# Kernel tuning notes

Measured on AMD Instinct MI355X. Metric: run time of the kernel, lower is better.

The kernel has to match this reference:

```python
"""Hybrid bidirectional encoder trunk: 4 interleaved layers (chunked gMLP spatial gating, windowed GQA with sinks + ALiBi, grouped 2-D Fourier mixing, chunked gMLP), each followed by a depthwise-conv gated FFN, all modulated adaLN-style by a per-sequence conditioning vector. Two request groups are run through the same parameter arrays.

Inputs: x_prompt (BATCH, SEQ, D_MODEL), x_sample (DEC_BATCH, DEC_SEQ, D_MODEL), c_prompt (BATCH, D_MODEL), c_sample (DEC_BATCH, D_MODEL), weights.
Outputs: (y_prompt (BATCH, SEQ, D_MODEL), y_sample (DEC_BATCH, DEC_SEQ, D_MODEL)).
"""
import jax, jax.numpy as jnp
from jax import lax

D_MODEL = 1024
BATCH = 2
SEQ = 8192
DEPTH = 4
DEC_BATCH = 1
DEC_SEQ = 16384

N_MIXERS = 3
N_LAYERS_A = (DEPTH + 2) // 3
N_LAYERS_B = (DEPTH + 1) // 3
N_LAYERS_C = DEPTH // 3
CHUNK = 128
A_WIDTH = D_MODEL
A_GROUPS = 8
A_HEAD = A_WIDTH // A_GROUPS
B_HEADS = 16
B_KV_HEADS = 4
B_HEAD_DIM = 64
B_Q_PER_KV = B_HEADS // B_KV_HEADS
WINDOW = 128
BLOCK = 128
C_WIDTH = D_MODEL
C_GROUPS = 8
C_GROUP_DIM = C_WIDTH // C_GROUPS
FF_DIM = 2816
CONV_WIDTH = 3
EPS = 1e-6
NEG_INF = -1e30


def rmsnorm(x, g):
    xf = x.astype(jnp.float32)
    y = xf * lax.rsqrt(jnp.mean(xf * xf, axis=-1, keepdims=True) + EPS)
    return y.astype(x.dtype) * g


def alibi_slopes():
    return jnp.exp2(-8.0 * jnp.arange(1, B_HEADS + 1, dtype=jnp.float32) / B_HEADS)


def gmlp_chunk_mixer(h, w_in, g_v, w_s, b_s, w_out):
    b, s, _ = h.shape
    uv = jax.nn.gelu(h @ w_in, approximate=False)
    u, v = jnp.split(uv, 2, axis=-1)
    v = rmsnorm(v, g_v).reshape(b, s // CHUNK, CHUNK, A_GROUPS, A_HEAD)
    sv = jnp.einsum("gts,bnsgd->bntgd", w_s, v) + b_s.T[None, None, :, :, None]
    return (u * sv.reshape(b, s, A_WIDTH)) @ w_out


def windowed_gqa_mixer(h, w_qkv, sinks, w_o):
    b, s, _ = h.shape
    nb = s // BLOCK
    qkv = h @ w_qkv
    q, k, v = jnp.split(qkv, [B_HEADS * B_HEAD_DIM, (B_HEADS + B_KV_HEADS) * B_HEAD_DIM], axis=-1)
    q = q.reshape(b, nb, BLOCK, B_KV_HEADS, B_Q_PER_KV, B_HEAD_DIM)

    def band(t):
        t = t.reshape(b, s, B_KV_HEADS, B_HEAD_DIM)
        tp = jnp.pad(t, ((0, 0), (BLOCK, BLOCK), (0, 0), (0, 0)))
        tp = tp.reshape(b, nb + 2, BLOCK, B_KV_HEADS, B_HEAD_DIM)
        return jnp.concatenate([tp[:, :-2], tp[:, 1:-1], tp[:, 2:]], axis=2)

    kb, vb = band(k), band(v)
    scores = jnp.einsum("bnqkgd,bnskd->bnkgqs", q, kb,
                        preferred_element_type=jnp.float32) * (B_HEAD_DIM ** -0.5)
    qpos = jnp.arange(nb)[:, None, None] * BLOCK + jnp.arange(BLOCK)[None, :, None]
    kpos = (jnp.arange(nb)[:, None, None] - 1) * BLOCK + jnp.arange(3 * BLOCK)[None, None, :]
    dist = jnp.abs(qpos - kpos)
    valid = (dist <= WINDOW) & (kpos >= 0) & (kpos < s)
    slopes = alibi_slopes().reshape(B_KV_HEADS, B_Q_PER_KV)
    alibi = -slopes[None, :, :, None, None] * dist.astype(jnp.float32)[:, None, None]
    scores = jnp.where(valid[None, :, None, None], scores + alibi[None], NEG_INF)
    sink = jnp.broadcast_to(
        sinks.astype(jnp.float32).reshape(B_KV_HEADS, B_Q_PER_KV)[None, None, :, :, None, None],
        scores.shape[:-1] + (1,))
    p = jax.nn.softmax(jnp.concatenate([scores, sink], axis=-1), axis=-1)[..., :-1]
    o = jnp.einsum("bnkgqs,bnskd->bnqkgd", p.astype(vb.dtype), vb)
    return o.reshape(b, s, B_HEADS * B_HEAD_DIM) @ w_o


def fourier_mixer(h, w_in, w_out):
    b, s, _ = h.shape
    z = (h @ w_in).reshape(b, s, C_GROUPS, C_GROUP_DIM).astype(jnp.float32)
    f = jnp.real(jnp.fft.fft2(z, axes=(1, 3), norm="ortho")).astype(h.dtype)
    return f.reshape(b, s, C_WIDTH) @ w_out


def conv_gated_ffn(h, w_up, w_conv, b_conv, w_down):
    s = h.shape[1]
    up = h @ w_up
    p = jnp.pad(up, ((0, 0), (1, 1), (0, 0)))
    up = p[:, :s] * w_conv[0] + p[:, 1:s + 1] * w_conv[1] + p[:, 2:] * w_conv[2] + b_conv
    a, g = jnp.split(up, 2, axis=-1)
    return (a * jax.nn.silu(g)) @ w_down


def trunk(x, c, w_ada, b_ada, norm_g, a_w_in, a_g_v, a_w_s, a_b_s, a_w_out,
          b_w_qkv, b_sinks, b_w_o, c_w_in, c_w_out,
          f_w_up, f_w_conv, f_b_conv, f_w_down, g_final):
    cs = jax.nn.silu(c)
    for i in range(DEPTH):
        mod = cs @ w_ada[i] + b_ada[i]
        sh1, sc1, gt1, sh2, sc2, gt2 = jnp.split(mod[:, None, :], 6, axis=-1)
        h = rmsnorm(x, norm_g[i, 0]) * (1 + sc1) + sh1
        kind, j = i % N_MIXERS, i // N_MIXERS
        if kind == 0:
            m = gmlp_chunk_mixer(h, a_w_in[j], a_g_v[j], a_w_s[j], a_b_s[j], a_w_out[j])
        elif kind == 1:
            m = windowed_gqa_mixer(h, b_w_qkv[j], b_sinks[j], b_w_o[j])
        else:
            m = fourier_mixer(h, c_w_in[j], c_w_out[j])
        x = x + gt1 * m
        h = rmsnorm(x, norm_g[i, 1]) * (1 + sc2) + sh2
        x = x + gt2 * conv_gated_ffn(h, f_w_up[i], f_w_conv[i], f_b_conv[i], f_w_down[i])
    return rmsnorm(x, g_final)


def setup_inputs(seed: int = 0) -> dict:
    key = jax.random.key(seed)
    ks = jax.random.split(key, 24)
    D = D_MODEL
    f32 = jnp.float32

    def nrm(k, shape, scale):
        return jax.random.normal(k, shape, f32) * scale

    qkv_w = (B_HEADS + 2 * B_KV_HEADS) * B_HEAD_DIM
    conv_center = jnp.zeros((CONV_WIDTH, 1), f32).at[1].set(1.0)
    return {
        "x_prompt": nrm(ks[0], (BATCH, SEQ, D), 1.0),
        "x_sample": nrm(ks[1], (DEC_BATCH, DEC_SEQ, D), 1.0),
        "c_prompt": nrm(ks[2], (BATCH, D), 1.0),
        "c_sample": nrm(ks[3], (DEC_BATCH, D), 1.0),
        "w_ada": nrm(ks[4], (DEPTH, D, 6 * D), 0.5 * D ** -0.5),
        "b_ada": nrm(ks[5], (DEPTH, 6 * D), 0.01),
        "norm_g": 1.0 + nrm(ks[6], (DEPTH, 2, D), 0.05),
        "a_w_in": nrm(ks[7], (N_LAYERS_A, D, 2 * A_WIDTH), D ** -0.5),
        "a_g_v": 1.0 + nrm(ks[8], (N_LAYERS_A, A_WIDTH), 0.05),
        "a_w_s": nrm(ks[9], (N_LAYERS_A, A_GROUPS, CHUNK, CHUNK), CHUNK ** -0.5),
        "a_b_s": 1.0 + nrm(ks[10], (N_LAYERS_A, A_GROUPS, CHUNK), 0.1),
        "a_w_out": nrm(ks[11], (N_LAYERS_A, A_WIDTH, D), A_WIDTH ** -0.5),
        "b_w_qkv": nrm(ks[12], (N_LAYERS_B, D, qkv_w), D ** -0.5),
        "b_sinks": nrm(ks[13], (N_LAYERS_B, B_HEADS), 0.5),
        "b_w_o": nrm(ks[14], (N_LAYERS_B, B_HEADS * B_HEAD_DIM, D), (B_HEADS * B_HEAD_DIM) ** -0.5),
        "c_w_in": nrm(ks[15], (N_LAYERS_C, D, C_WIDTH), D ** -0.5),
        "c_w_out": nrm(ks[16], (N_LAYERS_C, C_WIDTH, D), C_WIDTH ** -0.5),
        "f_w_up": nrm(ks[17], (DEPTH, D, 2 * FF_DIM), D ** -0.5),
        "f_w_conv": conv_center[None] + nrm(ks[18], (DEPTH, CONV_WIDTH, 2 * FF_DIM), 0.2),
        "f_b_conv": nrm(ks[19], (DEPTH, 2 * FF_DIM), 0.01),
        "f_w_down": nrm(ks[20], (DEPTH, FF_DIM, D), FF_DIM ** -0.5),
        "g_final": 1.0 + nrm(ks[21], (D,), 0.05),
    }


def reference(x_prompt, x_sample, c_prompt, c_sample, w_ada, b_ada, norm_g,
              a_w_in, a_g_v, a_w_s, a_b_s, a_w_out, b_w_qkv, b_sinks, b_w_o,
              c_w_in, c_w_out, f_w_up, f_w_conv, f_b_conv, f_w_down, g_final):
    y_prompt = trunk(x_prompt, c_prompt, w_ada, b_ada, norm_g, a_w_in, a_g_v, a_w_s, a_b_s,
                     a_w_out, b_w_qkv, b_sinks, b_w_o, c_w_in, c_w_out,
                     f_w_up, f_w_conv, f_b_conv, f_w_down, g_final)
    y_sample = trunk(x_sample, c_sample, w_ada, b_ada, norm_g, a_w_in, a_g_v, a_w_s, a_b_s,
                     a_w_out, b_w_qkv, b_sinks, b_w_o, c_w_in, c_w_out,
                     f_w_up, f_w_conv, f_b_conv, f_w_down, g_final)
    return (y_prompt, y_sample)
```

## Files before the change

kernel.hip:

```cpp
#include <hip/hip_runtime.h>
#include <hip/hip_cooperative_groups.h>
#include <cstdio>
namespace cg = cooperative_groups;

#define LAS __attribute__((address_space(3)))
typedef unsigned short bf16_t;
typedef short bf16x8 __attribute__((ext_vector_type(8)));
typedef short bf16x4 __attribute__((ext_vector_type(4)));
typedef float f32x4 __attribute__((ext_vector_type(4)));
typedef unsigned u32x4 __attribute__((ext_vector_type(4)));
typedef unsigned u32x2 __attribute__((ext_vector_type(2)));

constexpr int DM = 1024, MTOK = 32768, FFD = 2816, NUP = 5632, MODW = 6144;
constexpr float EPSN = 1e-6f;
constexpr int NTHR = 512;
constexpr int LDS_BYTES = 147456;

constexpr size_t al256(size_t x) { return (x + 255) & ~(size_t)255; }
constexpr size_t WS_SS = 0;
constexpr size_t SS_BYTES = (size_t)11 * MTOK * 4;
constexpr size_t WS_MOD = al256(WS_SS + SS_BYTES);
constexpr size_t WS_GS = al256(WS_MOD + (size_t)4 * 3 * MODW * 4);
constexpr size_t WS_BG1 = al256(WS_GS + (size_t)9 * 3 * DM * 4);
constexpr size_t WS_BUP = al256(WS_BG1 + (size_t)4 * 3 * 2048 * 4);
constexpr size_t WS_CW = al256(WS_BUP + (size_t)4 * 3 * NUP * 4);
constexpr size_t WS_TAB = al256(WS_CW + (size_t)4 * 4 * NUP * 4);
constexpr size_t TAB_CT64 = 0, TAB_ST64 = 8192, TAB_CT128 = 16384, TAB_ST128 = 16384 + 32768;
constexpr size_t WS_BAR = al256(WS_TAB + 81920);
constexpr size_t BAR_BYTES = 3456 * 4;
constexpr size_t WS_WF32 = al256(WS_BAR + BAR_BYTES);
constexpr size_t WS_WAIN = al256(WS_WF32 + (size_t)2048 * 1024 * 4);
constexpr size_t WS_WAOUT = al256(WS_WAIN + (size_t)2 * 2048 * 1024 * 2);
constexpr size_t WS_WQKV = al256(WS_WAOUT + (size_t)2 * 1024 * 1024 * 2);
constexpr size_t WS_WO = al256(WS_WQKV + (size_t)1536 * 1024 * 2);
constexpr size_t WS_WCIN = al256(WS_WO + (size_t)1024 * 1024 * 2);
// ... 99 lines not shown
            PG8_LDB(B1, 0, 1); PG8_STAGE(PG8_SB(0, 0), b2, voffB);
            PG8_BAR; PG8_WAIT_L(0); PG8_MMA(0, 1, At, B1); PG8_BAR;
            PG8_LDA(At, 0, 1); PG8_STAGE(PG8_SA(0, 0), a2, voffA);
            PG8_BAR; PG8_WAIT_L(0); PG8_MMA(1, 0, At, B0); PG8_BAR; PG8_SCHED;
            PG8_STAGE(PG8_SB(0, 1), b2 + hstepB, voffB);
            PG8_WAIT_V(6); PG8_BAR; PG8_MMA(1, 1, At, B1); PG8_BAR;
            PG8_LDB(B0, 1, 0); PG8_SCHED; PG8_LDA(At, 1, 0); PG8_STAGE(PG8_SA(0, 1), a2 + hstepA, voffA);
            PG8_WAIT_L(8); PG8_BAR; PG8_WAIT_L(0); PG8_MMA(0, 0, At, B0); PG8_BAR; PG8_SCHED;
            PG8_LDB(B1, 1, 1); PG8_STAGE(PG8_SB(1, 0), b3, voffB);
            PG8_BAR; PG8_WAIT_L(0); PG8_MMA(0, 1, At, B1); PG8_BAR;
            PG8_LDA(At, 1, 1); PG8_STAGE(PG8_SA(1, 0), a3, voffA);
            PG8_BAR; PG8_WAIT_L(0); PG8_MMA(1, 0, At, B0); PG8_BAR; PG8_SCHED;
            PG8_STAGE(PG8_SB(1, 1), b3 + hstepB, voffB);
            PG8_WAIT_V(6); PG8_BAR; PG8_MMA(1, 1, At, B1); PG8_BAR;
        }
        E(acc, cur, wr, wc, fr, fq);
        if (!has_next) break;
#pragma unroll
        for (int a = 0; a < 2; ++a)
#pragma unroll
            for (int b = 0; b < 2; ++b)
#pragma unroll
                for (int m = 0; m < 4; ++m)
#pragma unroll
                    for (int n = 0; n < 2; ++n) acc[a][b][m][n] = (f32x4){0.f, 0.f, 0.f, 0.f};
        cur = nxt; cA = nA; cB = nB; ++ui;
    }
    PG8_WAIT_V(0);
    if (wr == 0) PG8_BAR;
    PG8_BAR;
#undef PG8_SA
// ... 10 lines not shown

typedef float f32x2 __attribute__((ext_vector_type(2)));
__device__ __forceinline__ f32x2 gelu_pk(f32x2 v) {
    const f32x2 av = __builtin_elementwise_abs(v), d = av * 0.2316418882f + 1.0f;
    f32x2 t; t.x = __builtin_amdgcn_rcpf(d.x); t.y = __builtin_amdgcn_rcpf(d.y);
    f32x2 q = t * 0.5307027145f + (-0.7265760135f); q = q * t + 0.7107068705f; q = q * t + (-0.142248368f); q = q * t + 0.127414796f; q = q * t;
    const f32x2 s = (v * v) * (-0.72134752044f);
    f32x2 e; e.x = __builtin_amdgcn_exp2f(s.x); e.y = __builtin_amdgcn_exp2f(s.y);
    const f32x2 m = v * (q * e), r = v - m;
    f32x2 o; o.x = v.x < 0.f ? m.x : r.x; o.y = v.y < 0.f ? m.y : r.y; return o;
}
__device__ __forceinline__ f32x4 gelu4(f32x4 v) { f32x2 a = gelu_pk((f32x2){v[0], v[1]}), b = gelu_pk((f32x2){v[2], v[3]}); return (f32x4){a.x, a.y, b.x, b.y}; }

template <int ACT> struct EpiAct {
    static constexpr bool PERM = true;
    bf16_t* O; int ldc; const float* bias; int nb; const float* ssin; float* vss; int vcol0;
    __device__ __forceinline__ void operator()(const f32x4 (&acc)[2][2][4][2], const Unit& u, int wr, int wc, int fr, int fq) const {
        asm volatile("" : "+v"(fr), "+v"(fq));
        const int row0 = u.pm * BM + wr * 64 + fr, col0 = u.pn * BM + wc * 32 + 8 * fq;
        const int seq = seq_of_row(u.pm * BM);
        const float* bp = bias + (size_t)seq * nb + col0;
        f32x4 bv[2][2]; float rsv[2][4];
#pragma unroll
        for (int bj = 0; bj < 2; ++bj)
#pragma unroll
            for (int n = 0; n < 2; ++n) bv[bj][n] = *(const f32x4*)(bp + bj * HALF + 4 * n);
#pragma unroll
        for (int ai = 0; ai < 2; ++ai)
#pragma unroll
            for (int m = 0; m < 4; ++m) rsv[ai][m] = ssin[row0 + ai * HALF + m * 16];
#pragma unroll
        for (int ai = 0; ai < 2; ++ai)
#pragma unroll
            for (int m = 0; m < 4; ++m) rsv[ai][m] = __builtin_amdgcn_rsqf(rsv[ai][m] * (1.0f / DM) + EPSN);
        const bool dov = (ACT == 1) && (u.pn * BM >= vcol0);
#pragma unroll
        for (int ai = 0; ai < 2; ++ai)
#pragma unroll
            for (int m = 0; m < 4; ++m) {
                const int r = row0 + ai * HALF + m * 16;
                const float rs = rsv[ai][m];
                bf16_t* rowp = O + (size_t)r * ldc + col0; float s = 0.f;
#pragma unroll
                for (int bj = 0; bj < 2; ++bj) { f32x4 v0 = acc[ai][bj][m][0] * rs + bv[bj][0], v1 = acc[ai][bj][m][1] * rs + bv[bj][1];
                    if (ACT == 1) { v0 = gelu4(v0); v1 = gelu4(v1); s += (v0[0] * v0[0] + v0[1] * v0[1]) + (v0[2] * v0[2] + v0[3] * v0[3]) + (v1[0] * v1[0] + v1[1] * v1[1]) + (v1[2] * v1[2] + v1[3] * v1[3]); }
                    u32x4 w; w.x = cvt_pk_bf16_asm(v0[0], v0[1]); w.y = cvt_pk_bf16_asm(v0[2], v0[3]); w.z = cvt_pk_bf16_asm(v1[0], v1[1]); w.w = cvt_pk_bf16_asm(v1[2], v1[3]);
                    *(u32x4*)(rowp + bj * HALF) = w; }
                if (ACT == 1) { s += __shfl_xor(s, 16); s += __shfl_xor(s, 32); if (dov && fq == 0) (void)__hip_atomic_fetch_add(vss + r, s, __ATOMIC_RELAXED, __HIP_MEMORY_SCOPE_AGENT); }
            }
    }
};

struct EpiRes {
    static constexpr bool PERM = false;
    const float* base0; const float* base1; float* xout; const float* gate; const float* gs; bf16_t* xb; float* ssn;
    __device__ __forceinline__ void operator()(const f32x4 (&acc)[2][2][4][2], const Unit& u, int wr, int wc, int fr, int fq) const {
        asm volatile("" : "+v"(fr), "+v"(fq));
        const int row0 = u.pm * BM + wr * 64 + fr, col0 = u.pn * BM + wc * 32 + 4 * fq;
        const int seq = seq_of_row(u.pm * BM);
        const float* gp = gate + (size_t)seq * MODW + col0; const float* gsp = gs + (size_t)seq * DM + col0;
        f32x4 gv[2][2], gsv[2][2];
#pragma unroll
        for (int bj = 0; bj < 2; ++bj)
#pragma unroll
            for (int n = 0; n < 2; ++n) { gv[bj][n] = *(const f32x4*)(gp + bj * HALF + n * 16); gsv[bj][n] = *(const f32x4*)(gsp + bj * HALF + n * 16); }
        const float* bbase = (u.pm * BM < 16384 ? base0 + (size_t)row0 * DM : base1 + (size_t)(row0 - 16384) * DM) + col0;
        f32x4 xr[3][2][2];
#pragma unroll
        for (int g0 = 0; g0 < 2; ++g0) { const float* bp = bbase + (size_t)((g0 >> 2) * HALF + (g0 & 3) * 16) * DM;
#pragma unroll
            for (int bj = 0; bj < 2; ++bj)
#pragma unroll
                for (int n = 0; n < 2; ++n) xr[g0][bj][n] = *(const f32x4*)(bp + bj * HALF + n * 16); }
#pragma unroll
        for (int g8 = 0; g8 < 8; ++g8) { const int ai = g8 >> 2, m = g8 & 3;
            if (g8 < 6) { const int gn = g8 + 2; const float* bp = bbase + (size_t)((gn >> 2) * HALF + (gn & 3) * 16) * DM;
#pragma unroll
                for (int bj = 0; bj < 2; ++bj)
#pragma unroll
                    for (int n = 0; n < 2; ++n) xr[gn % 3][bj][n] = *(const f32x4*)(bp + bj * HALF + n * 16); }
            const int r = row0 + ai * HALF + m * 16;
            float* op = xout + (size_t)r * DM + col0; float s = 0.f;
#pragma unroll
            for (int bj = 0; bj < 2; ++bj)
#pragma unroll
                for (int n = 0; n < 2; ++n) { const f32x4 xn = xr[g8 % 3][bj][n] + gv[bj][n] * acc[ai][bj][m][n];
                    *(f32x4*)(op + bj * HALF + n * 16) = xn; s += (xn[0] * xn[0] + xn[1] * xn[1]) + (xn[2] * xn[2] + xn[3] * xn[3]);
                    if (xb) { const f32x4 h = xn * gsv[bj][n]; u32x2 w; w.x = cvt_pk_bf16_asm(h[0], h[1]); w.y = cvt_pk_bf16_asm(h[2], h[3]);
                        *(u32x2*)(xb + (size_t)r * DM + col0 + bj * HALF + n * 16) = w; } }
            s += __shfl_xor(s, 16); s += __shfl_xor(s, 32); if (fq == 0) (void)__hip_atomic_fetch_add(ssn + r, s, __ATOMIC_RELAXED, __HIP_MEMORY_SCOPE_AGENT);
        }
    }
};

struct EpiUp {
    static constexpr bool PERM = true;
    bf16_t* act; const float* bias; const float* cw; const float* ssin; float* edge;
    __device__ __forceinline__ void operator()(const f32x4 (&acc)[2][2][4][2], const Unit& u, int wr, int wc, int fr, int fq) const {
        asm volatile("" : "+v"(fr), "+v"(fq));
        const int row0 = u.pm * BM + wr * 64 + fr, colt = u.pn * BM + wc * 32 + 8 * fq;
        const int seq = seq_of_row(u.pm * BM);
        const float* biasp = bias + (size_t)seq * NUP + colt; const float* cwp = cw + colt;
        float rs[2][4];
#pragma unroll
        for (int ai = 0; ai < 2; ++ai)
#pragma unroll
            for (int m = 0; m < 4; ++m) rs[ai][m] = ssin[row0 + ai * HALF + m * 16];
#pragma unroll
        for (int ai = 0; ai < 2; ++ai)
#pragma unroll
            for (int m = 0; m < 4; ++m) rs[ai][m] = __builtin_amdgcn_rsqf(rs[ai][m] * (1.0f / DM) + EPSN);
        u32x2 keep[2][4];
#pragma unroll
        for (int n = 0; n < 2; ++n) {
            f32x4 prm[2][5];
#pragma unroll
            for (int bj = 0; bj < 2; ++bj) { const int co = bj * HALF + 4 * n;
                prm[bj][0] = *(const f32x4*)(biasp + co); prm[bj][1] = *(const f32x4*)(cwp + co); prm[bj][2] = *(const f32x4*)(cwp + NUP + co); prm[bj][3] = *(const f32x4*)(cwp + 2 * NUP + co); prm[bj][4] = *(const f32x4*)(cwp + 3 * NUP + co); }
#pragma unroll
            for (int ai = 0; ai < 2; ++ai) {
                float* ep = edge + (size_t)(u.pm * 4 + ai * 2 + wr) * 4 * NUP + colt;
                f32x4 SG[4];
#pragma unroll
                for (int bjr = 0; bjr < 2; ++bjr) { const int bj = 1 - bjr; const int co = bj * HALF + 4 * n;
                    f32x4 U[4];
#pragma unroll
                    for (int m = 0; m < 4; ++m) U[m] = acc[ai][bj][m][n] * rs[ai][m] + prm[bj][0];
                    if (fr < 2) *(f32x4*)(ep + (size_t)fr * NUP + co) = U[0];
                    if (fr >= 14) *(f32x4*)(ep + (size_t)(fr - 12) * NUP + co) = U[3];
#pragma unroll
                    for (int m = 0; m < 4; ++m) { const f32x4 sp = (fr == 15 && m > 0) ? U[m > 0 ? m - 1 : 0] : U[m]; const f32x4 sn = (fr == 0 && m < 3) ? U[m < 3 ? m + 1 : 3] : U[m];
                        f32x4 pv, nv;
#pragma unroll
                        for (int j = 0; j < 4; ++j) { pv[j] = __int_as_float(__builtin_amdgcn_update_dpp(0, __float_as_int(sp[j]), 0x121, 0xf, 0xf, false)); nv[j] = __int_as_float(__builtin_amdgcn_update_dpp(0, __float_as_int(sn[j]), 0x12F, 0xf, 0xf, false)); }
                        const f32x4 R = prm[bj][1] * pv + prm[bj][2] * U[m] + prm[bj][3] * nv + prm[bj][4];
                        if (bj == 1) {
#pragma unroll
                            for (int j = 0; j < 4; ++j) SG[m][j] = R[j] * __builtin_amdgcn_rcpf(1.0f + __expf(-R[j])); }
                        else { const int r = row0 + ai * HALF + m * 16; const bool skip = (m == 0 && fr == 0) || (m == 3 && fr == 15);
                            const f32x4 o = R * SG[m]; u32x2 w; w.x = cvt_pk_bf16_asm(o[0], o[1]); w.y = cvt_pk_bf16_asm(o[2], o[3]);
                            if (n == 0) keep[ai][m] = w;
                            else { u32x4 w4; w4.x = keep[ai][m].x; w4.y = keep[ai][m].y; w4.z = w.x; w4.w = w.y; if (!skip) *(u32x4*)(act + (size_t)r * FFD + u.pn * 128 + wc * 32 + 8 * fq) = w4; } } } } }
        }
    }
};
}

__device__ __forceinline__ float silu_f(float x) { return x / (1.0f + __expf(-x)); }

__device__ void mod_task(int wv, const Params& p, int tk, float* ldsf) {
    const int tid = otid(wv), i = tk / 48, cgp = tk % 48;
    float* csL = ldsf; float* red = ldsf + 3072;
    for (int idx = tid; idx < 3072; idx += NTHR) { const int seq = idx >> 10, k = idx & 1023; const float c = seq < 2 ? p.cp[seq * DM + k] : p.csm[k]; csL[idx] = silu_f(c); }
    __syncthreads();
    const int quad = tid & 31, ksl = tid >> 5;
    const float* W = p.w_ada + (size_t)i * DM * MODW + (size_t)ksl * 64 * MODW + 128 * cgp + 4 * quad;
    f32x4 a0 = {0, 0, 0, 0}, a1 = {0, 0, 0, 0}, a2 = {0, 0, 0, 0};
// ... 63 lines not shown
    for (int kk = 0; kk < 128; ++kk) { const f32x4 w = *(const f32x4*)(wp + (size_t)kk * ld); a0 += w * s0[kk]; a1 += w * s0[MODW + kk]; a2 += w * s0[2 * MODW + kk]; }
    float* rp = red + (ksl * 64 + quad) * 12;
    *(f32x4*)(rp) = a0; *(f32x4*)(rp + 4) = a1; *(f32x4*)(rp + 8) = a2;
    __syncthreads();
    for (int idx = tid; idx < 768; idx += NTHR) { const int q = idx & 63, e = idx >> 6; float s = 0.f;
        for (int k = 0; k < 8; ++k) s += red[(k * 64 + q) * 12 + e];
        bias[(size_t)(e >> 2) * nb + 256 * grp + 4 * q + (e & 3)] = s; }
    __syncthreads();
}

__device__ __forceinline__ f32x4 mfma16(bf16x8 a, bf16x8 b, f32x4 c) { return __builtin_amdgcn_mfma_f32_16x16x32_bf16(a, b, c, 0, 0, 0); }

__device__ void sg_phase(int wv, const Params& p, int jl, unsigned char* lds) {
    const int tid = otid(wv), lane = tid & 63, w = __builtin_amdgcn_readfirstlane(tid >> 6), lr = lane & 15, lq = lane >> 4;
    bf16_t* uv = (bf16_t*)(p.ws + WS_BIG1);
    const float* vss = (const float*)(p.ws + WS_SS) + (size_t)(9 + jl) * MTOK;
    constexpr int PW = 136;
    bf16_t* WsL = (bf16_t*)lds; bf16_t* VTL = WsL + 128 * PW; float* rsL = (float*)(VTL + 128 * PW);
    for (int unit = blockIdx.x; unit < 2048; unit += gridDim.x) {
        const int ch = unit >> 3, g = unit & 7, t0 = ch * 128;
        if (tid < 128) rsL[tid] = 1.0f / sqrtf(vss[t0 + tid] * (1.0f / DM) + EPSN);
        __syncthreads();
        const float* ws = p.a_w_s + ((size_t)jl * 8 + g) * 128 * 128;
#pragma unroll
        for (int ps = 0; ps < 8; ++ps) { const int idx = tid + ps * NTHR, t = idx >> 5, s4 = (idx & 31) * 4;
            const f32x4 wv = *(const f32x4*)(ws + t * 128 + s4); const f32x4 r4 = *(const f32x4*)(rsL + s4); const f32x4 x = wv * r4;
            u32x2 pk; pk.x = cvt_pk_bf16(x[0], x[1]); pk.y = cvt_pk_bf16(x[2], x[3]); *(u32x2*)(WsL + t * PW + s4) = pk; }
#pragma unroll
        for (int ps = 0; ps < 4; ++ps) { const int idx = tid + ps * NTHR, s = idx & 127, d8 = (idx >> 7) * 8;
            const bf16x8 v = *(const bf16x8*)(uv + (size_t)(t0 + s) * 2048 + 1024 + g * 128 + d8);
#pragma unroll
            for (int e = 0; e < 8; ++e) VTL[(d8 + e) * PW + s] = (bf16_t)v[e]; }
        __syncthreads();
        bf16x8 af[4];
#pragma unroll
        for (int kk = 0; kk < 4; ++kk) af[kk] = *(const bf16x8*)(WsL + (16 * w + lr) * PW + 32 * kk + 8 * lq);
// ... 236 lines not shown
    __syncthreads();
}

__global__ void __launch_bounds__(NTHR, 2) mega(Params p) {
    extern __shared__ __attribute__((aligned(16))) unsigned char lds[];
    cg::grid_group grid = cg::this_grid();
    const int G = gridDim.x, bid = blockIdx.x;
    const int wv = __builtin_amdgcn_readfirstlane(threadIdx.x >> 6);
    volatile LAS unsigned* xst = (volatile LAS unsigned*)((LAS unsigned char*)lds + (LDS_BYTES - 16));
    if (threadIdx.x == 0) { xst[0] = 0u; xst[1] = 0u; }
    __syncthreads();
    const XcdBarrier xbar = xcd_barrier_post((unsigned*)(p.ws + WS_BAR), xst);
    float* ldsf = (float*)lds;
#define WSPTRS \
    size_t wsoff_ = 0; asm volatile("" : "+s"(wsoff_)); unsigned char* ws = p.ws + wsoff_; \
    float* ssb = (float*)(ws + WS_SS); float* mod = (float*)(ws + WS_MOD); float* gsT = (float*)(ws + WS_GS); \
    float* biasG1 = (float*)(ws + WS_BG1); float* biasUP = (float*)(ws + WS_BUP); float* cwT = (float*)(ws + WS_CW); \
    bf16_t* xb = (bf16_t*)(ws + WS_XB); bf16_t* big1 = (bf16_t*)(ws + WS_BIG1); \
    bf16_t* wain = (bf16_t*)(ws + WS_WAIN); bf16_t* waout = (bf16_t*)(ws + WS_WAOUT); bf16_t* wqkv = (bf16_t*)(ws + WS_WQKV); bf16_t* wo = (bf16_t*)(ws + WS_WO); \
    bf16_t* wcin = (bf16_t*)(ws + WS_WCIN); bf16_t* wf = (bf16_t*)(ws + WS_WF); bf16_t* wup = (bf16_t*)(ws + WS_WUP); bf16_t* wdn = (bf16_t*)(ws + WS_WDN); \
    (void)ssb; (void)mod; (void)gsT; (void)biasG1; (void)biasUP; (void)cwT; (void)xb; (void)big1; (void)wain; (void)waout; (void)wqkv; (void)wo; (void)wcin; (void)wf; (void)wup; (void)wdn;
    {
    WSPTRS
    const int tid = otid(wv);
    for (int idx = bid * NTHR + tid; idx < 10 * MTOK / 4; idx += G * NTHR) *(f32x4*)(ssb + MTOK + 4 * (size_t)idx) = (f32x4){0.f, 0.f, 0.f, 0.f};
    if (bid < 192) mod_task(wv, p, bid, ldsf);
    { bf16_t* tab = (bf16_t*)(ws + WS_TAB);
        for (int idx = bid * NTHR + tid; idx < 4096 + 16384; idx += G * NTHR) {
            if (idx < 4096) { const int ka = idx >> 6, a = idx & 63; const float x = 2.0f * (float)((ka * a) & 63) / 64.0f; tab[TAB_CT64 / 2 + idx] = f2bf(cospif(x) * 0.125f); tab[TAB_ST64 / 2 + idx] = f2bf(sinpif(x) * 0.125f); }
            else { const int i2 = idx - 4096, ka = i2 >> 7, a = i2 & 127; const float x = 2.0f * (float)((ka * a) & 127) / 128.0f; tab[TAB_CT128 / 2 + i2] = f2bf(cospif(x) * 0.08838834764831845f); tab[TAB_ST128 / 2 + i2] = f2bf(sinpif(x) * 0.08838834764831845f); } } }
    if (bid >= G - 128) wf_task(wv, p, bid - (G - 128), ldsf);
    convert_matrix(wv, p.a_w_in, 1024, 2048, 2048, 0, wain, ldsf, 0);
    convert_matrix(wv, p.a_w_in + (size_t)1024 * 2048, 1024, 2048, 2048, 0, wain + (size_t)2048 * 1024, ldsf, 128);
    convert_matrix(wv, p.a_w_out, 1024, 1024, 1024, 0, waout, ldsf, 0);
    convert_matrix(wv, p.a_w_out + (size_t)1024 * 1024, 1024, 1024, 1024, 0, waout + (size_t)1024 * 1024, ldsf, 64);
    convert_matrix(wv, p.b_w_qkv, 1024, 1536, 1536, 0, wqkv, ldsf, 128);
    convert_matrix(wv, p.b_w_o, 1024, 1024, 1024, 0, wo, ldsf, 224);
    convert_matrix(wv, p.c_w_in, 1024, 1024, 1024, 0, wcin, ldsf, 32);
    convert_matrix(wv, p.f_w_up, 1024, NUP, NUP, 1, wup, ldsf, 96);
    convert_matrix(wv, p.f_w_down, FFD, 1024, 1024, 0, wdn, ldsf, 192);
// ... 13 lines not shown
        bias_task(wv, W, ld, perm, sh, bo, nb, grp, ldsf);
    }
    for (int idx = bid * NTHR + tid; idx < 9 * 3 * DM; idx += G * NTHR) { const int ni = idx / (3 * DM), seq = (idx / DM) % 3, c = idx % DM;
        float v; if (ni == 8) v = p.g_final[c]; else { const int i = ni >> 1, t = ni & 1; v = p.norm_g[(i * 2 + t) * DM + c] * (1.0f + mod[((size_t)i * 3 + seq) * MODW + (t ? 4 : 1) * DM + c]); }
        gsT[idx] = v; }
    for (int idx = bid * NTHR + tid; idx < 4 * 4 * NUP; idx += G * NTHR) { const int i = idx / (4 * NUP), q = (idx / NUP) & 3, n = idx % NUP; const int oc = upcol(n);
        cwT[idx] = q < 3 ? p.f_w_conv[((size_t)i * 3 + q) * NUP + oc] : p.f_b_conv[(size_t)i * NUP + oc]; }
    convert_matrix(wv, (const float*)(ws + WS_WF32), 2048, 1024, 1024, 0, wf, ldsf, 48);
    { const int wid = tid >> 6, lane = tid & 63;
        for (int r = bid * 8 + wid; r < MTOK; r += G * 8) { const int seq = seq_of_row(r);
            const float* xr = r < 16384 ? p.xp + (size_t)r * DM : p.xs + (size_t)(r - 16384) * DM; float s = 0.f; f32x4 v[4];
#pragma unroll
            for (int jj = 0; jj < 4; ++jj) { v[jj] = *(const f32x4*)(xr + jj * 256 + 4 * lane); s += (v[jj][0] * v[jj][0] + v[jj][1] * v[jj][1]) + (v[jj][2] * v[jj][2] + v[jj][3] * v[jj][3]); }
#pragma unroll
            for (int o = 32; o >= 1; o >>= 1) s += __shfl_xor(s, o);
            if (lane == 0) ssb[r] = s;
#pragma unroll
            for (int jj = 0; jj < 4; ++jj) { const int c = jj * 256 + 4 * lane; u32x2 wv; float h[4];
#pragma unroll
                for (int j = 0; j < 4; ++j) h[j] = v[jj][j] * (p.norm_g[c + j] * (1.0f + mod[(size_t)seq * MODW + DM + c + j]));
                wv.x = cvt_pk_bf16(h[0], h[1]); wv.y = cvt_pk_bf16(h[2], h[3]); *(u32x2*)(xb + (size_t)r * DM + c) = wv; } } }
    xcd_barrier(xbar, wv);
    }

    LAS unsigned char* ldsl = (LAS unsigned char*)lds;
    for (int i = 0; i < 4; ++i) {
        WSPTRS
        const int kind = i % 3, jl = i / 3;
        {   pg8::StaticOrder S; const float* ssin = ssb + (size_t)(2 * i) * MTOK;
            if (kind == 0) { pg8::Gemm g{xb, wain + (size_t)jl * 2048 * 1024, MTOK, 2048, 1024, 1024}; S.init(MTOK, 2048, G, bid);
                pg8::EpiAct<1> E{big1, 2048, biasG1 + (size_t)i * 3 * 2048, 2048, ssin, ssb + (size_t)(9 + jl) * MTOK, 1024};
#ifndef NO_G1A
                pg8::gemm_phase<pg8::EpiAct<1>>(wv, ldsl, g, S, E);
#endif
 }
            else { const int N = kind == 1 ? 1536 : 1024; pg8::Gemm g{xb, kind == 1 ? wqkv : wcin, MTOK, N, 1024, 1024}; S.init(MTOK, N, G, bid);
                pg8::EpiAct<0> E{big1, N, biasG1 + (size_t)i * 3 * 2048, N, ssin, nullptr, 0};
#ifndef NO_G1B
                pg8::gemm_phase<pg8::EpiAct<0>>(wv, ldsl, g, S, E);
#endif
 }
        }
        xcd_barrier(xbar, wv);
        if (i < 3) {
// ... 18 lines not shown
        }
#endif
        xcd_barrier(xbar, wv);
        for (int half = 0; half < 2; ++half) {
            if (half == 1) {
                {   pg8::Gemm g{xb, wup + (size_t)(i & 1) * NUP * 1024, MTOK, NUP, 1024, 1024}; pg8::StaticOrder S; S.init(MTOK, NUP, G, bid);
                    pg8::EpiUp E{(bf16_t*)(ws + WS_ACT), biasUP + (size_t)i * 3 * NUP, cwT + (size_t)i * 4 * NUP, ssb + (size_t)(2 * i + 1) * MTOK, (float*)(ws + WS_EDGE)};
#ifndef NO_UP
                    pg8::gemm_phase<pg8::EpiUp>(wv, ldsl, g, S, E);
#endif
 }
                xcd_barrier(xbar, wv);
                fix_phase(wv, p, i);
                xcd_barrier(xbar, wv);
            }
            pg8::Gemm g; const float* gate; const float* gsn; bf16_t* xbo = xb; float* ssn; const float* b0 = p.out; const float* b1 = p.out + (size_t)16384 * DM;
            if (half == 0) {
                if (kind == 0) g = pg8::Gemm{big1, waout + (size_t)jl * 1024 * 1024, MTOK, 1024, 1024, 2048};
                else if (kind == 1) g = pg8::Gemm{big1, wo, MTOK, 1024, 1024, 1536};
                else g = pg8::Gemm{big1, wf, MTOK, 1024, 2048, 2048};
                gate = mod + (size_t)i * 3 * MODW + 2 * DM; gsn = gsT + (size_t)(2 * i + 1) * 3 * DM; ssn = ssb + (size_t)(2 * i + 1) * MTOK;
                if (i == 0) { b0 = p.xp; b1 = p.xs; }
            } else {
                g = pg8::Gemm{(const bf16_t*)(ws + WS_ACT), wdn + (size_t)(i & 1) * 1024 * FFD, MTOK, 1024, FFD, FFD};
                gate = mod + (size_t)i * 3 * MODW + 5 * DM; gsn = gsT + (size_t)(2 * i + 2) * 3 * DM; ssn = ssb + (size_t)(2 * i + 2) * MTOK;
                if (i == 3) xbo = nullptr;
            }
            pg8::StaticOrder S; S.init(MTOK, 1024, G, bid);
            pg8::EpiRes E{b0, b1, p.out, gate, gsn, xbo, ssn};
#ifndef NO_RES
            pg8::gemm_phase<pg8::EpiRes>(wv, ldsl, g, S, E);
#endif
            xcd_barrier(xbar, wv);
        }
    }
    { const float* ssF = (const float*)(p.ws + WS_SS) + (size_t)8 * MTOK; const int tid = otid(wv);
        for (size_t idx = (size_t)bid * NTHR + tid; idx < (size_t)MTOK * DM / 4; idx += (size_t)G * NTHR) { const int r = (int)(idx >> 8), c = (int)(idx & 255) * 4;
            const float rs = 1.0f / sqrtf(ssF[r] * (1.0f / DM) + EPSN); f32x4 v = *(const f32x4*)(p.out + (size_t)r * DM + c); const f32x4 gf = *(const f32x4*)(p.g_final + c);
            v = v * rs * gf; *(f32x4*)(p.out + (size_t)r * DM + c) = v; } }
}

extern "C" void kernel_launch(void* const* d_in, const int* in_sizes, int n_in, void* d_out, int out_size, void* d_ws, size_t ws_size, hipStream_t stream) {
    static int grid_blocks = 0;
    if (!grid_blocks) {
        if (ws_size < WS_END) { fprintf(stderr, "kernel_launch: workspace too small: %zu < %zu\n", ws_size, (size_t)WS_END); grid_blocks = -1; return; }
        int dev = 0, cus = 0, per_cu = 0;
        hipGetDevice(&dev);
        hipDeviceGetAttribute(&cus, hipDeviceAttributeMultiprocessorCount, dev);
        hipFuncSetAttribute((const void*)mega, hipFuncAttributeMaxDynamicSharedMemorySize, LDS_BYTES);
        hipOccupancyMaxActiveBlocksPerMultiprocessor(&per_cu, (const void*)mega, NTHR, LDS_BYTES);
        if (per_cu < 1) { fprintf(stderr, "kernel_launch: occupancy query says %d blocks per CU\n", per_cu); per_cu = 1; }
        grid_blocks = cus;
        (void)hipGetLastError();
    }
// ... 13 lines not shown
```

Before: 4.452 ms.

## Store residual stream in bf16 and use fixed-point integer atomics for row sums

```diff
diff --git a/kernel.hip b/kernel.hip
--- a/kernel.hip
+++ b/kernel.hip
@@ -13,12 +13,14 @@
 
 constexpr int DM = 1024, MTOK = 32768, FFD = 2816, NUP = 5632, MODW = 6144;
 constexpr float EPSN = 1e-6f;
+typedef unsigned long long u64;
+constexpr float SSK = 1048576.0f, SSKI = 1.0f / (1048576.0f * 1024.0f);
 constexpr int NTHR = 512;
 constexpr int LDS_BYTES = 147456;
 
 constexpr size_t al256(size_t x) { return (x + 255) & ~(size_t)255; }
 constexpr size_t WS_SS = 0;
-constexpr size_t SS_BYTES = (size_t)11 * MTOK * 4;
+constexpr size_t SS_BYTES = (size_t)11 * MTOK * 8;
 constexpr size_t WS_MOD = al256(WS_SS + SS_BYTES);
 constexpr size_t WS_GS = al256(WS_MOD + (size_t)4 * 3 * MODW * 4);
 constexpr size_t WS_BG1 = al256(WS_GS + (size_t)9 * 3 * DM * 4);
@@ -148,7 +150,7 @@
             PG8_STAGE(PG8_SB(1, 1), b3 + hstepB, voffB);
             PG8_WAIT_V(6); PG8_BAR; PG8_MMA(1, 1, At, B1); PG8_BAR;
         }
-        E(acc, cur, wr, wc, fr, fq);
+        { const int t2_ = otid(wv); E(acc, cur, wr, wc, t2_ & 15, (t2_ & 63) >> 4); }
         if (!has_next) break;
 #pragma unroll
         for (int a = 0; a < 2; ++a)
@@ -189,7 +191,7 @@
 
 template <int ACT> struct EpiAct {
     static constexpr bool PERM = true;
-    bf16_t* O; int ldc; const float* bias; int nb; const float* ssin; float* vss; int vcol0;
+    bf16_t* O; int ldc; const float* bias; int nb; const u64* ssin; u64* vss; int vcol0;
     __device__ __forceinline__ void operator()(const f32x4 (&acc)[2][2][4][2], const Unit& u, int wr, int wc, int fr, int fq) const {
         asm volatile("" : "+v"(fr), "+v"(fq));
         const int row0 = u.pm * BM + wr * 64 + fr, col0 = u.pn * BM + wc * 32 + 8 * fq;
@@ -203,11 +205,11 @@
 #pragma unroll
         for (int ai = 0; ai < 2; ++ai)
 #pragma unroll
-            for (int m = 0; m < 4; ++m) rsv[ai][m] = ssin[row0 + ai * HALF + m * 16];
+            for (int m = 0; m < 4; ++m) rsv[ai][m] = (float)ssin[row0 + ai * HALF + m * 16];
 #pragma unroll
         for (int ai = 0; ai < 2; ++ai)
 #pragma unroll
-            for (int m = 0; m < 4; ++m) rsv[ai][m] = __builtin_amdgcn_rsqf(rsv[ai][m] * (1.0f / DM) + EPSN);
+            for (int m = 0; m < 4; ++m) rsv[ai][m] = __builtin_amdgcn_rsqf(rsv[ai][m] * SSKI + EPSN);
         const bool dov = (ACT == 1) && (u.pn * BM >= vcol0);
 #pragma unroll
         for (int ai = 0; ai < 2; ++ai)
@@ -221,56 +223,53 @@
                     if (ACT == 1) { v0 = gelu4(v0); v1 = gelu4(v1); s += (v0[0] * v0[0] + v0[1] * v0[1]) + (v0[2] * v0[2] + v0[3] * v0[3]) + (v1[0] * v1[0] + v1[1] * v1[1]) + (v1[2] * v1[2] + v1[3] * v1[3]); }
                     u32x4 w; w.x = cvt_pk_bf16_asm(v0[0], v0[1]); w.y = cvt_pk_bf16_asm(v0[2], v0[3]); w.z = cvt_pk_bf16_asm(v1[0], v1[1]); w.w = cvt_pk_bf16_asm(v1[2], v1[3]);
                     *(u32x4*)(rowp + bj * HALF) = w; }
-                if (ACT == 1) { s += __shfl_xor(s, 16); s += __shfl_xor(s, 32); if (dov && fq == 0) (void)__hip_atomic_fetch_add(vss + r, s, __ATOMIC_RELAXED, __HIP_MEMORY_SCOPE_AGENT); }
+                if (ACT == 1) { s += __shfl_xor(s, 16); s += __shfl_xor(s, 32); if (dov && fq == 0) (void)__hip_atomic_fetch_add(vss + r, (u64)(s * SSK), __ATOMIC_RELAXED, __HIP_MEMORY_SCOPE_AGENT); }
             }
     }
 };
 
 struct EpiRes {
-    static constexpr bool PERM = false;
-    const float* base0; const float* base1; float* xout; const float* gate; const float* gs; bf16_t* xb; float* ssn;
+    static constexpr bool PERM = true;
+    const float* xf0; const float* xf1; bf16_t* xh; const float* gate; const float* gs; bf16_t* xb; u64* ssn;
     __device__ __forceinline__ void operator()(const f32x4 (&acc)[2][2][4][2], const Unit& u, int wr, int wc, int fr, int fq) const {
         asm volatile("" : "+v"(fr), "+v"(fq));
-        const int row0 = u.pm * BM + wr * 64 + fr, col0 = u.pn * BM + wc * 32 + 4 * fq;
+        const int row0 = u.pm * BM + wr * 64 + fr, col0 = u.pn * BM + wc * 32 + 8 * fq;
         const int seq = seq_of_row(u.pm * BM);
         const float* gp = gate + (size_t)seq * MODW + col0; const float* gsp = gs + (size_t)seq * DM + col0;
         f32x4 gv[2][2], gsv[2][2];
 #pragma unroll
         for (int bj = 0; bj < 2; ++bj)
 #pragma unroll
-            for (int n = 0; n < 2; ++n) { gv[bj][n] = *(const f32x4*)(gp + bj * HALF + n * 16); gsv[bj][n] = *(const f32x4*)(gsp + bj * HALF + n * 16); }
-        const float* bbase = (u.pm * BM < 16384 ? base0 + (size_t)row0 * DM : base1 + (size_t)(row0 - 16384) * DM) + col0;
-        f32x4 xr[3][2][2];
-#pragma unroll
-        for (int g0 = 0; g0 < 2; ++g0) { const float* bp = bbase + (size_t)((g0 >> 2) * HALF + (g0 & 3) * 16) * DM;
-#pragma unroll
-            for (int bj = 0; bj < 2; ++bj)
-#pragma unroll
-                for (int n = 0; n < 2; ++n) xr[g0][bj][n] = *(const f32x4*)(bp + bj * HALF + n * 16); }
+            for (int n = 0; n < 2; ++n) { gv[bj][n] = *(const f32x4*)(gp + bj * HALF + 4 * n); gsv[bj][n] = *(const f32x4*)(gsp + bj * HALF + 4 * n); }
+        const bool f32in = (xf0 != nullptr);
+        const float* fbase = f32in ? ((u.pm * BM < 16384 ? xf0 + (size_t)row0 * DM : xf1 + (size_t)(row0 - 16384) * DM) + col0) : nullptr;
+        bf16_t* hbase = xh + (size_t)row0 * DM + col0;
+        f32x4 xr[1][2][2];
+#define ERES_LOAD(slot, g) do { const size_t ro_ = (size_t)(((g) >> 2) * HALF + ((g) & 3) * 16) * DM; \
+            if (f32in) { _Pragma("unroll") for (int bj = 0; bj < 2; ++bj) _Pragma("unroll") for (int n = 0; n < 2; ++n) xr[slot][bj][n] = *(const f32x4*)(fbase + ro_ + bj * HALF + 4 * n); } \
+            else { _Pragma("unroll") for (int bj = 0; bj < 2; ++bj) { const u32x4 q_ = *(const u32x4*)(hbase + ro_ + bj * HALF); \
+                xr[slot][bj][0] = (f32x4){__uint_as_float(q_.x << 16), __uint_as_float(q_.x & 0xffff0000u), __uint_as_float(q_.y << 16), __uint_as_float(q_.y & 0xffff0000u)}; \
+                xr[slot][bj][1] = (f32x4){__uint_as_float(q_.z << 16), __uint_as_float(q_.z & 0xffff0000u), __uint_as_float(q_.w << 16), __uint_as_float(q_.w & 0xffff0000u)}; } } } while (0)
 #pragma unroll
         for (int g8 = 0; g8 < 8; ++g8) { const int ai = g8 >> 2, m = g8 & 3;
-            if (g8 < 6) { const int gn = g8 + 2; const float* bp = bbase + (size_t)((gn >> 2) * HALF + (gn & 3) * 16) * DM;
-#pragma unroll
-                for (int bj = 0; bj < 2; ++bj)
-#pragma unroll
-                    for (int n = 0; n < 2; ++n) xr[gn % 3][bj][n] = *(const f32x4*)(bp + bj * HALF + n * 16); }
-            const int r = row0 + ai * HALF + m * 16;
-            float* op = xout + (size_t)r * DM + col0; float s = 0.f;
-#pragma unroll
-            for (int bj = 0; bj < 2; ++bj)
-#pragma unroll
-                for (int n = 0; n < 2; ++n) { const f32x4 xn = xr[g8 % 3][bj][n] + gv[bj][n] * acc[ai][bj][m][n];
-                    *(f32x4*)(op + bj * HALF + n * 16) = xn; s += (xn[0] * xn[0] + xn[1] * xn[1]) + (xn[2] * xn[2] + xn[3] * xn[3]);
-                    if (xb) { const f32x4 h = xn * gsv[bj][n]; u32x2 w; w.x = cvt_pk_bf16_asm(h[0], h[1]); w.y = cvt_pk_bf16_asm(h[2], h[3]);
-                        *(u32x2*)(xb + (size_t)r * DM + col0 + bj * HALF + n * 16) = w; } }
-            s += __shfl_xor(s, 16); s += __shfl_xor(s, 32); if (fq == 0) (void)__hip_atomic_fetch_add(ssn + r, s, __ATOMIC_RELAXED, __HIP_MEMORY_SCOPE_AGENT);
+            ERES_LOAD(0, g8);
+            const int r = row0 + ai * HALF + m * 16; float s = 0.f;
+#pragma unroll
+            for (int bj = 0; bj < 2; ++bj) { const f32x4 x0 = xr[0][bj][0] + gv[bj][0] * acc[ai][bj][m][0], x1 = xr[0][bj][1] + gv[bj][1] * acc[ai][bj][m][1];
+                s += (x0[0] * x0[0] + x0[1] * x0[1]) + (x0[2] * x0[2] + x0[3] * x0[3]) + (x1[0] * x1[0] + x1[1] * x1[1]) + (x1[2] * x1[2] + x1[3] * x1[3]);
+                u32x4 w; w.x = cvt_pk_bf16_asm(x0[0], x0[1]); w.y = cvt_pk_bf16_asm(x0[2], x0[3]); w.z = cvt_pk_bf16_asm(x1[0], x1[1]); w.w = cvt_pk_bf16_asm(x1[2], x1[3]);
+                *(u32x4*)(xh + (size_t)r * DM + col0 + bj * HALF) = w;
+                if (xb) { const f32x4 h0 = x0 * gsv[bj][0], h1 = x1 * gsv[bj][1]; u32x4 wb; wb.x = cvt_pk_bf16_asm(h0[0], h0[1]); wb.y = cvt_pk_bf16_asm(h0[2], h0[3]); wb.z = cvt_pk_bf16_asm(h1[0], h1[1]); wb.w = cvt_pk_bf16_asm(h1[2], h1[3]);
+                    *(u32x4*)(xb + (size_t)r * DM + col0 + bj * HALF) = wb; } }
+            s += __shfl_xor(s, 16); s += __shfl_xor(s, 32); if (fq == 0) (void)__hip_atomic_fetch_add(ssn + r, (u64)(s * SSK), __ATOMIC_RELAXED, __HIP_MEMORY_SCOPE_AGENT);
         }
+#undef ERES_LOAD
     }
 };
 
 struct EpiUp {
     static constexpr bool PERM = true;
-    bf16_t* act; const float* bias; const float* cw; const float* ssin; float* edge;
+    bf16_t* act; const float* bias; const float* cw; const u64* ssin; float* edge;
     __device__ __forceinline__ void operator()(const f32x4 (&acc)[2][2][4][2], const Unit& u, int wr, int wc, int fr, int fq) const {
         asm volatile("" : "+v"(fr), "+v"(fq));
         const int row0 = u.pm * BM + wr * 64 + fr, colt = u.pn * BM + wc * 32 + 8 * fq;
@@ -280,12 +279,11 @@
 #pragma unroll
         for (int ai = 0; ai < 2; ++ai)
 #pragma unroll
-            for (int m = 0; m < 4; ++m) rs[ai][m] = ssin[row0 + ai * HALF + m * 16];
+            for (int m = 0; m < 4; ++m) rs[ai][m] = (float)ssin[row0 + ai * HALF + m * 16];
 #pragma unroll
         for (int ai = 0; ai < 2; ++ai)
 #pragma unroll
-            for (int m = 0; m < 4; ++m) rs[ai][m] = __builtin_amdgcn_rsqf(rs[ai][m] * (1.0f / DM) + EPSN);
-        u32x2 keep[2][4];
+            for (int m = 0; m < 4; ++m) rs[ai][m] = __builtin_amdgcn_rsqf(rs[ai][m] * SSKI + EPSN);
 #pragma unroll
         for (int n = 0; n < 2; ++n) {
             f32x4 prm[2][5];
@@ -314,8 +312,7 @@
                             for (int j = 0; j < 4; ++j) SG[m][j] = R[j] * __builtin_amdgcn_rcpf(1.0f + __expf(-R[j])); }
                         else { const int r = row0 + ai * HALF + m * 16; const bool skip = (m == 0 && fr == 0) || (m == 3 && fr == 15);
                             const f32x4 o = R * SG[m]; u32x2 w; w.x = cvt_pk_bf16_asm(o[0], o[1]); w.y = cvt_pk_bf16_asm(o[2], o[3]);
-                            if (n == 0) keep[ai][m] = w;
-                            else { u32x4 w4; w4.x = keep[ai][m].x; w4.y = keep[ai][m].y; w4.z = w.x; w4.w = w.y; if (!skip) *(u32x4*)(act + (size_t)r * FFD + u.pn * 128 + wc * 32 + 8 * fq) = w4; } } } } }
+                            if (!skip) *(u32x2*)(act + (size_t)r * FFD + u.pn * 128 + wc * 32 + 8 * fq + 4 * n) = w; } } } }
         }
     }
 };
@@ -409,12 +406,12 @@
 __device__ void sg_phase(int wv, const Params& p, int jl, unsigned char* lds) {
     const int tid = otid(wv), lane = tid & 63, w = __builtin_amdgcn_readfirstlane(tid >> 6), lr = lane & 15, lq = lane >> 4;
     bf16_t* uv = (bf16_t*)(p.ws + WS_BIG1);
-    const float* vss = (const float*)(p.ws + WS_SS) + (size_t)(9 + jl) * MTOK;
+    const u64* vss = (const u64*)(p.ws + WS_SS) + (size_t)(9 + jl) * MTOK;
     constexpr int PW = 136;
     bf16_t* WsL = (bf16_t*)lds; bf16_t* VTL = WsL + 128 * PW; float* rsL = (float*)(VTL + 128 * PW);
     for (int unit = blockIdx.x; unit < 2048; unit += gridDim.x) {
         const int ch = unit >> 3, g = unit & 7, t0 = ch * 128;
-        if (tid < 128) rsL[tid] = 1.0f / sqrtf(vss[t0 + tid] * (1.0f / DM) + EPSN);
+        if (tid < 128) rsL[tid] = 1.0f / sqrtf((float)vss[t0 + tid] * SSKI + EPSN);
         __syncthreads();
         const float* ws = p.a_w_s + ((size_t)jl * 8 + g) * 128 * 128;
 #pragma unroll
@@ -681,7 +678,7 @@
     float* ldsf = (float*)lds;
 #define WSPTRS \
     size_t wsoff_ = 0; asm volatile("" : "+s"(wsoff_)); unsigned char* ws = p.ws + wsoff_; \
-    float* ssb = (float*)(ws + WS_SS); float* mod = (float*)(ws + WS_MOD); float* gsT = (float*)(ws + WS_GS); \
+    u64* ssb = (u64*)(ws + WS_SS); float* mod = (float*)(ws + WS_MOD); float* gsT = (float*)(ws + WS_GS); \
     float* biasG1 = (float*)(ws + WS_BG1); float* biasUP = (float*)(ws + WS_BUP); float* cwT = (float*)(ws + WS_CW); \
     bf16_t* xb = (bf16_t*)(ws + WS_XB); bf16_t* big1 = (bf16_t*)(ws + WS_BIG1); \
     bf16_t* wain = (bf16_t*)(ws + WS_WAIN); bf16_t* waout = (bf16_t*)(ws + WS_WAOUT); bf16_t* wqkv = (bf16_t*)(ws + WS_WQKV); bf16_t* wo = (bf16_t*)(ws + WS_WO); \
@@ -690,7 +687,7 @@
     {
     WSPTRS
     const int tid = otid(wv);
-    for (int idx = bid * NTHR + tid; idx < 10 * MTOK / 4; idx += G * NTHR) *(f32x4*)(ssb + MTOK + 4 * (size_t)idx) = (f32x4){0.f, 0.f, 0.f, 0.f};
+    for (int idx = bid * NTHR + tid; idx < 10 * MTOK / 2; idx += G * NTHR) *(u32x4*)(ssb + MTOK + 2 * (size_t)idx) = (u32x4){0u, 0u, 0u, 0u};
     if (bid < 192) mod_task(wv, p, bid, ldsf);
     { bf16_t* tab = (bf16_t*)(ws + WS_TAB);
         for (int idx = bid * NTHR + tid; idx < 4096 + 16384; idx += G * NTHR) {
@@ -734,7 +731,7 @@
             for (int jj = 0; jj < 4; ++jj) { v[jj] = *(const f32x4*)(xr + jj * 256 + 4 * lane); s += (v[jj][0] * v[jj][0] + v[jj][1] * v[jj][1]) + (v[jj][2] * v[jj][2] + v[jj][3] * v[jj][3]); }
 #pragma unroll
             for (int o = 32; o >= 1; o >>= 1) s += __shfl_xor(s, o);
-            if (lane == 0) ssb[r] = s;
+            if (lane == 0) ssb[r] = (u64)(s * SSK);
 #pragma unroll
             for (int jj = 0; jj < 4; ++jj) { const int c = jj * 256 + 4 * lane; u32x2 wv; float h[4];
 #pragma unroll
@@ -747,7 +744,7 @@
     for (int i = 0; i < 4; ++i) {
         WSPTRS
         const int kind = i % 3, jl = i / 3;
-        {   pg8::StaticOrder S; const float* ssin = ssb + (size_t)(2 * i) * MTOK;
+        {   pg8::StaticOrder S; const u64* ssin = ssb + (size_t)(2 * i) * MTOK;
             if (kind == 0) { pg8::Gemm g{xb, wain + (size_t)jl * 2048 * 1024, MTOK, 2048, 1024, 1024}; S.init(MTOK, 2048, G, bid);
                 pg8::EpiAct<1> E{big1, 2048, biasG1 + (size_t)i * 3 * 2048, 2048, ssin, ssb + (size_t)(9 + jl) * MTOK, 1024};
 #ifndef NO_G1A
@@ -796,7 +793,7 @@
                 fix_phase(wv, p, i);
                 xcd_barrier(xbar, wv);
             }
-            pg8::Gemm g; const float* gate; const float* gsn; bf16_t* xbo = xb; float* ssn; const float* b0 = p.out; const float* b1 = p.out + (size_t)16384 * DM;
+            pg8::Gemm g; const float* gate; const float* gsn; bf16_t* xbo = xb; u64* ssn; const float* b0 = nullptr; const float* b1 = nullptr;
             if (half == 0) {
                 if (kind == 0) g = pg8::Gemm{big1, waout + (size_t)jl * 1024 * 1024, MTOK, 1024, 1024, 2048};
                 else if (kind == 1) g = pg8::Gemm{big1, wo, MTOK, 1024, 1024, 1536};
@@ -809,17 +806,29 @@
                 if (i == 3) xbo = nullptr;
             }
             pg8::StaticOrder S; S.init(MTOK, 1024, G, bid);
-            pg8::EpiRes E{b0, b1, p.out, gate, gsn, xbo, ssn};
+            pg8::EpiRes E{b0, b1, (bf16_t*)p.out, gate, gsn, xbo, ssn};
 #ifndef NO_RES
             pg8::gemm_phase<pg8::EpiRes>(wv, ldsl, g, S, E);
 #endif
             xcd_barrier(xbar, wv);
         }
     }
-    { const float* ssF = (const float*)(p.ws + WS_SS) + (size_t)8 * MTOK; const int tid = otid(wv);
-        for (size_t idx = (size_t)bid * NTHR + tid; idx < (size_t)MTOK * DM / 4; idx += (size_t)G * NTHR) { const int r = (int)(idx >> 8), c = (int)(idx & 255) * 4;
-            const float rs = 1.0f / sqrtf(ssF[r] * (1.0f / DM) + EPSN); f32x4 v = *(const f32x4*)(p.out + (size_t)r * DM + c); const f32x4 gf = *(const f32x4*)(p.g_final + c);
-            v = v * rs * gf; *(f32x4*)(p.out + (size_t)r * DM + c) = v; } }
+    { const u64* ssF = (const u64*)(p.ws + WS_SS) + (size_t)8 * MTOK; const int tid = otid(wv);
+        const bf16_t* xh = (const bf16_t*)p.out; bf16_t* xcp = (bf16_t*)(p.ws + WS_BIG1);
+        for (size_t idx = (size_t)bid * NTHR + tid; idx < (size_t)16384 * DM / 8; idx += (size_t)G * NTHR) { const int r = 16384 + (int)(idx >> 7), c = (int)(idx & 127) * 8;
+            const u32x4 q = *(const u32x4*)(xh + (size_t)r * DM + c); const u32x4 q2 = *(const u32x4*)(xh + (size_t)(r - 16384) * DM + c);
+            *(u32x4*)(xcp + (size_t)(r - 16384) * DM + c) = q2;
+            const float rs = 1.0f / sqrtf((float)ssF[r] * SSKI + EPSN); const f32x4 g0 = *(const f32x4*)(p.g_final + c), g1 = *(const f32x4*)(p.g_final + c + 4);
+            f32x4 v0 = {__uint_as_float(q.x << 16), __uint_as_float(q.x & 0xffff0000u), __uint_as_float(q.y << 16), __uint_as_float(q.y & 0xffff0000u)};
+            f32x4 v1 = {__uint_as_float(q.z << 16), __uint_as_float(q.z & 0xffff0000u), __uint_as_float(q.w << 16), __uint_as_float(q.w & 0xffff0000u)};
+            *(f32x4*)(p.out + (size_t)r * DM + c) = v0 * rs * g0; *(f32x4*)(p.out + (size_t)r * DM + c + 4) = v1 * rs * g1; }
+        xcd_barrier(xbar, wv);
+        for (size_t idx = (size_t)bid * NTHR + tid; idx < (size_t)16384 * DM / 8; idx += (size_t)G * NTHR) { const int r = (int)(idx >> 7), c = (int)(idx & 127) * 8;
+            const u32x4 q = *(const u32x4*)(xcp + (size_t)r * DM + c);
+            const float rs = 1.0f / sqrtf((float)ssF[r] * SSKI + EPSN); const f32x4 g0 = *(const f32x4*)(p.g_final + c), g1 = *(const f32x4*)(p.g_final + c + 4);
+            f32x4 v0 = {__uint_as_float(q.x << 16), __uint_as_float(q.x & 0xffff0000u), __uint_as_float(q.y << 16), __uint_as_float(q.y & 0xffff0000u)};
+            f32x4 v1 = {__uint_as_float(q.z << 16), __uint_as_float(q.z & 0xffff0000u), __uint_as_float(q.w << 16), __uint_as_float(q.w & 0xffff0000u)};
+            *(f32x4*)(p.out + (size_t)r * DM + c) = v0 * rs * g0; *(f32x4*)(p.out + (size_t)r * DM + c + 4) = v1 * rs * g1; } }
 }
 
 extern "C" void kernel_launch(void* const* d_in, const int* in_sizes, int n_in, void* d_out, int out_size, void* d_ws, size_t ws_size, hipStream_t stream) {
```

Result: no change. 4.384 ms (-1.5%).
